# Optimization experiments

Measured on AMD Instinct MI355X. Metric: run time of the kernel, lower is better.

Reference implementation:

```python
"""Hybrid parallel-branch backbone block for a latent diffusion / flow-matching generator.

Inputs:
  x     (BATCH, SEQ, D_MODEL)      noisy latent tokens on a GRID_W-wide grid (row = t // GRID_W, col = t % GRID_W)
  c     (BATCH, D_MODEL)           per-sample conditioning (timestep + pooled condition)
  ctx   (BATCH, CTX_LEN, D_MODEL)  context tokens (un-noised prefix, no positions)
  c_ctx (D_MODEL,)                 learned modulation vector for the context tokens
  plus per-layer weights stacked along a leading DEPTH axis.
Output:
  (BATCH, SEQ, D_MODEL) latent stream after DEPTH layers.

Each layer: sandwich RMSNorm + adaLN modulation, ONE combined input projection whose columns are
partitioned among three parallel mixers (A: dense GQA with QK-RMSNorm + 2-D axial rotary, B: differential
attention, C: windowed GQA with a learned sink logit), each branch multiplied by its own SiLU gate path,
projected to D_MODEL, merged by per-channel sigmoid gates computed from the input, then one output
projection. Context tokens go through the same weights (modulated by c_ctx) and read only context keys;
latent queries read their latent keys plus all context keys in one softmax.
"""
import math
import jax, jax.numpy as jnp
from jax import lax
import numpy as np

D_MODEL = 1024
BATCH = 16
SEQ = 2048
DEPTH = 4

GRID_W = 64
CTX_LEN = 256
HEAD_DIM = 64
QBLK = 128
WINDOW = 128
ROPE_THETA = 10000.0
ROPE_PAIRS = HEAD_DIM // 4
EPS = 1e-6
SUBLN_EPS = 1e-5
ATTN_SCALE = HEAD_DIM ** -0.5

A_HEADS = D_MODEL // 128
A_KV = A_HEADS // 4
A_G = A_HEADS // A_KV
A_W = A_HEADS * HEAD_DIM
A_KVW = A_KV * HEAD_DIM
B_HEADS = D_MODEL // 256
B_W = B_HEADS * 2 * HEAD_DIM
C_HEADS = D_MODEL // 128
C_KV = C_HEADS // 4
C_G = C_HEADS // C_KV
C_W = C_HEADS * HEAD_DIM
C_KVW = C_KV * HEAD_DIM

IN_SIZES = (A_W, A_KVW, A_KVW, A_W,
            B_W, B_W, B_W, B_W,
            C_W, C_KVW, C_KVW, C_W)
IN_WIDTH = sum(IN_SIZES)


def rmsnorm(x, g, eps=EPS):
    xf = x.astype(jnp.float32)
    y = xf * lax.rsqrt(jnp.mean(xf * xf, axis=-1, keepdims=True) + eps)
    return (y * g.astype(jnp.float32)).astype(x.dtype)


def axial_rope_tables(rows, dtype):
    row = jnp.repeat(jnp.arange(rows), GRID_W).astype(jnp.float32)
    col = jnp.tile(jnp.arange(GRID_W), rows).astype(jnp.float32)
    freqs = ROPE_THETA ** (-jnp.arange(ROPE_PAIRS, dtype=jnp.float32) / ROPE_PAIRS)
    ang_r = row[:, None] * freqs
    ang_c = col[:, None] * freqs
    ang = jnp.concatenate([ang_r, ang_r, ang_c, ang_c], axis=-1)
    return jnp.cos(ang).astype(dtype), jnp.sin(ang).astype(dtype)


def rope(x, cos, sin):
    xs = x.reshape(x.shape[:-1] + (2, 2, ROPE_PAIRS))
    rot = jnp.concatenate([-xs[..., 1:, :], xs[..., :1, :]], axis=-2).reshape(x.shape)
    return x * cos[:, None, :] + rot * sin[:, None, :]


def project(h, w_in, qn_g, kn_g, cos, sin):
    """Single combined projection, partitioned among the three mixers. cos=None -> no positions (context)."""
    B, T, _ = h.shape
    idx = [int(v) for v in np.cumsum(IN_SIZES)[:-1]]
    qa, ka, va, ga, qb, kb, vb, gb, qc, kc, vc, gc = jnp.split(h @ w_in, idx, axis=-1)
    qa = rmsnorm(qa.reshape(B, T, A_HEADS, HEAD_DIM), qn_g)
    ka = rmsnorm(ka.reshape(B, T, A_KV, HEAD_DIM), kn_g)
    qb = qb.reshape(B, T, 2 * B_HEADS, HEAD_DIM)
    kb = kb.reshape(B, T, 2 * B_HEADS, HEAD_DIM)
    qc = qc.reshape(B, T, C_HEADS, HEAD_DIM)
    kc = kc.reshape(B, T, C_KV, HEAD_DIM)
    if cos is not None:
        qa, ka, qb, kb, qc, kc = [rope(t, cos, sin) for t in (qa, ka, qb, kb, qc, kc)]
    return (qa.reshape(B, T, A_KV, A_G, HEAD_DIM), ka, va.reshape(B, T, A_KV, HEAD_DIM), ga,
            qb.reshape(B, T, B_HEADS, 2, HEAD_DIM), kb.reshape(B, T, B_HEADS, 2, HEAD_DIM),
            vb.reshape(B, T, B_HEADS, 2 * HEAD_DIM), gb,
            qc.reshape(B, T, C_KV, C_G, HEAD_DIM), kc, vc.reshape(B, T, C_KV, HEAD_DIM), gc)


def gqa_attend(q, k, v, sink=None):
    s = jnp.einsum('bqkgd,btkd->bkgqt', q, k).astype(jnp.float32) * ATTN_SCALE
    if sink is not None:
        kvh, g = q.shape[2], q.shape[3]
        col = jnp.broadcast_to(sink.reshape(kvh, g)[None, :, :, None, None].astype(jnp.float32),
                               s.shape[:-1] + (1,))
        p = jax.nn.softmax(jnp.concatenate([s, col], axis=-1), axis=-1)[..., :-1]
    else:
        p = jax.nn.softmax(s, axis=-1)
    return jnp.einsum('bkgqt,btkd->bqkgd', p.astype(v.dtype), v)


def diff_attend(q, k, v, lam):
    s = jnp.einsum('bqhcd,bthcd->bhcqt', q, k).astype(jnp.float32) * ATTN_SCALE
    p = jax.nn.softmax(s, axis=-1)
    a = p[:, :, 0] - lam * p[:, :, 1]
    return jnp.einsum('bhqt,bthe->bqhe', a.astype(v.dtype), v)


def diff_post(o, g, lam_init):
    B, T = o.shape[:2]
    return (rmsnorm(o, g, SUBLN_EPS) * (1.0 - lam_init)).reshape(B, T, B_W)


def query_blocked(fn, q):
    B, S = q.shape[:2]
    nblk = S // QBLK
    qb = jnp.moveaxis(q.reshape((B, nblk, QBLK) + q.shape[2:]), 1, 0)
    ob = lax.map(fn, qb)
    return jnp.moveaxis(ob, 0, 1).reshape((B, S) + ob.shape[3:])


def window_attend(q, k, v, kc, vc, sink):
    """Latent queries: one softmax over all context keys + latent keys with |i-j| <= WINDOW + sink logit.
    q (B, S, KV, G, d); k, v (B, S, KV, d); kc, vc (B, C, KV, d); sink (C_HEADS,)."""
    B, S = q.shape[:2]
    nblk = S // QBLK
    ncx = kc.shape[1]

    def band(t):
        tp = jnp.pad(t, ((0, 0), (QBLK, QBLK), (0, 0), (0, 0))).reshape((B, nblk + 2, QBLK) + t.shape[2:])
        return jnp.moveaxis(jnp.concatenate([tp[:, :-2], tp[:, 1:-1], tp[:, 2:]], axis=2), 1, 0)

    qpos = jnp.arange(S).reshape(nblk, QBLK)
    kpos = (jnp.arange(nblk)[:, None] - 1) * QBLK + jnp.arange(3 * QBLK)[None, :]
    mask = ((jnp.abs(qpos[:, :, None] - kpos[:, None, :]) <= WINDOW)
            & (kpos >= 0)[:, None, :] & (kpos < S)[:, None, :])
    qb = jnp.moveaxis(q.reshape((B, nblk, QBLK) + q.shape[2:]), 1, 0)
    sink_l = sink.reshape(C_KV, C_G).astype(jnp.float32)

    def f(args):
        qblk, kblk, vblk, mblk = args
        s_loc = jnp.einsum('bqkgd,btkd->bkgqt', qblk, kblk).astype(jnp.float32) * ATTN_SCALE
        s_loc = jnp.where(mblk[None, None, None], s_loc, -jnp.inf)
        s_ctx = jnp.einsum('bqkgd,btkd->bkgqt', qblk, kc).astype(jnp.float32) * ATTN_SCALE
        col = jnp.broadcast_to(sink_l[None, :, :, None, None], s_ctx.shape[:-1] + (1,))
        p = jax.nn.softmax(jnp.concatenate([s_ctx, s_loc, col], axis=-1), axis=-1)
        p_ctx = p[..., :ncx].astype(v.dtype)
        p_loc = p[..., ncx:-1].astype(v.dtype)
        return (jnp.einsum('bkgqt,btkd->bqkgd', p_ctx, vc)
                + jnp.einsum('bkgqt,btkd->bqkgd', p_loc, vblk))

    ob = lax.map(f, (qb, band(k), band(v), mask))
    return jnp.moveaxis(ob, 0, 1).reshape((B, S) + ob.shape[3:])


def merge_out(h, oa, ob, oc, ga, gb, gc, w_br_a, w_br_b, w_br_c, w_mg, b_mg, w_out):
    B, T, _ = h.shape
    pa = (oa.reshape(B, T, A_W) * jax.nn.silu(ga)) @ w_br_a
    pb = (ob * jax.nn.silu(gb)) @ w_br_b
    pc = (oc.reshape(B, T, C_W) * jax.nn.silu(gc)) @ w_br_c
    g_a, g_b, g_c = jnp.split(jax.nn.sigmoid(h @ w_mg + b_mg), 3, axis=-1)
    return (g_a * pa + g_b * pb + g_c * pc) @ w_out


def setup_inputs(seed: int = 0) -> dict:
    key = jax.random.key(seed)
    ks = jax.random.split(key, 24)
    f32 = jnp.float32
    n = lambda k, shape, s: jax.random.normal(k, shape, f32) * s
    D = D_MODEL
    return {
        "x": n(ks[0], (BATCH, SEQ, D), 1.0),
        "c": n(ks[1], (BATCH, D), 1.0),
        "ctx": n(ks[2], (BATCH, CTX_LEN, D), 1.0),
        "c_ctx": n(ks[3], (D,), 1.0),
        "w_ada": n(ks[4], (DEPTH, D, 3 * D), 0.5 * D ** -0.5),
        "b_ada": n(ks[5], (DEPTH, 3 * D), 0.02),
        "g_pre": 1.0 + n(ks[6], (DEPTH, D), 0.02),
        "g_post": 1.0 + n(ks[7], (DEPTH, D), 0.02),
        "w_in": n(ks[8], (DEPTH, D, IN_WIDTH), D ** -0.5),
        "q_norm": 1.0 + n(ks[9], (DEPTH, HEAD_DIM), 0.02),
        "k_norm": 1.0 + n(ks[10], (DEPTH, HEAD_DIM), 0.02),
        "lam_q1": n(ks[11], (DEPTH, HEAD_DIM), 0.1),
        "lam_k1": n(ks[12], (DEPTH, HEAD_DIM), 0.1),
        "lam_q2": n(ks[13], (DEPTH, HEAD_DIM), 0.1),
        "lam_k2": n(ks[14], (DEPTH, HEAD_DIM), 0.1),
        "subln": 1.0 + n(ks[15], (DEPTH, 2 * HEAD_DIM), 0.02),
        "sink": n(ks[16], (DEPTH, C_HEADS), 0.5),
        "w_br_a": n(ks[17], (DEPTH, A_W, D), A_W ** -0.5),
        "w_br_b": n(ks[18], (DEPTH, B_W, D), B_W ** -0.5),
        "w_br_c": n(ks[19], (DEPTH, C_W, D), C_W ** -0.5),
        "w_mg": n(ks[20], (DEPTH, D, 3 * D), D ** -0.5),
        "b_mg": n(ks[21], (DEPTH, 3 * D), 0.1),
        "w_out": n(ks[22], (DEPTH, D, D), D ** -0.5),
    }


def reference(x, c, ctx, c_ctx, w_ada, b_ada, g_pre, g_post, w_in, q_norm, k_norm,
              lam_q1, lam_k1, lam_q2, lam_k2, subln, sink, w_br_a, w_br_b, w_br_c,
              w_mg, b_mg, w_out):
    S = x.shape[1]
    ROWS = S // GRID_W
    cos, sin = axial_rope_tables(ROWS, x.dtype)
    sc = jax.nn.silu(c)
    scc = jax.nn.silu(c_ctx)
    cx = ctx
    for l in range(DEPTH):
        last = l == DEPTH - 1
        shift, scale, gate = jnp.split(sc @ w_ada[l] + b_ada[l], 3, axis=-1)
        shift_c, scale_c, gate_c = jnp.split(scc @ w_ada[l] + b_ada[l], 3, axis=-1)
        h = rmsnorm(x, g_pre[l]) * (1.0 + scale[:, None]) + shift[:, None]
        hc = rmsnorm(cx, g_pre[l]) * (1.0 + scale_c) + shift_c
        (qa, ka, va, ga, qb, kb, vb, gb, qc, kc, vc, gc) = project(h, w_in[l], q_norm[l], k_norm[l], cos, sin)
        (cqa, cka, cva, cga, cqb, ckb, cvb, cgb, cqc, ckc, cvc, cgc) = project(hc, w_in[l], q_norm[l], k_norm[l], None, None)
        lam_init = 0.8 - 0.6 * math.exp(-0.3 * l)
        lam = (jnp.exp(jnp.sum(lam_q1[l].astype(jnp.float32) * lam_k1[l].astype(jnp.float32)))
               - jnp.exp(jnp.sum(lam_q2[l].astype(jnp.float32) * lam_k2[l].astype(jnp.float32)))
               + lam_init)
        ka_all = jnp.concatenate([cka, ka], axis=1)
        va_all = jnp.concatenate([cva, va], axis=1)
        kb_all = jnp.concatenate([ckb, kb], axis=1)
        vb_all = jnp.concatenate([cvb, vb], axis=1)
        oa = query_blocked(lambda qblk: gqa_attend(qblk, ka_all, va_all), qa)
        ob = diff_post(query_blocked(lambda qblk: diff_attend(qblk, kb_all, vb_all, lam), qb), subln[l], lam_init)
        oc = window_attend(qc, kc, vc, ckc, cvc, sink[l])
        y = merge_out(h, oa, ob, oc, ga, gb, gc, w_br_a[l], w_br_b[l], w_br_c[l], w_mg[l], b_mg[l], w_out[l])
        if not last:
            coa = gqa_attend(cqa, cka, cva)
            cob = diff_post(diff_attend(cqb, ckb, cvb, lam), subln[l], lam_init)
            coc = gqa_attend(cqc, ckc, cvc, sink[l])
            yc = merge_out(hc, coa, cob, coc, cga, cgb, cgc, w_br_a[l], w_br_b[l], w_br_c[l], w_mg[l], b_mg[l], w_out[l])
            cx = cx + gate_c * rmsnorm(yc, g_post[l])
        x = x + gate[:, None] * rmsnorm(y, g_post[l])
    return x
```

## Files before the change

### kernel.hip

```cpp
#include <hip/hip_runtime.h>
#include <hip/hip_cooperative_groups.h>
#include <cstdio>
#include <cstdint>
namespace cg = cooperative_groups;

typedef unsigned short bf16_t;
typedef short bf16x8 __attribute__((ext_vector_type(8)));
typedef float f32x16 __attribute__((ext_vector_type(16)));
typedef unsigned u32x4 __attribute__((ext_vector_type(4)));
typedef float f32x4 __attribute__((ext_vector_type(4)));
typedef unsigned u32x2 __attribute__((ext_vector_type(2)));

constexpr int NB = 16, SEQ = 2048, CTXL = 256, TT = 2304, DM = 1024, NLAY = 4, INW = 4608, N1 = 7680;
constexpr int CB = 8, NTC = CB * TT;
constexpr int LDS_BYTES = 147456;
constexpr int NTHR = 512;
constexpr int LROW = 144;
constexpr float LOG2E = 1.4426950408889634f;

#define MFMA(a, b, c) __builtin_amdgcn_mfma_f32_32x32x16_bf16((a), (b), (c), 0, 0, 0)

constexpr size_t al256(size_t x) { return (x + 255) & ~(size_t)255; }
constexpr size_t OFF_W1T = 0;
constexpr size_t OFF_WBRT = OFF_W1T + al256((size_t)NLAY * N1 * DM * 2);
// ... 308 lines not shown
__device__ __forceinline__ int panel_of(int pi) { return pi < 64 ? (pi >> 3) * 9 + 1 + (pi & 7) : (pi - 64) * 9; }
__device__ __forceinline__ unsigned panel_want(int mt, int inst) { return 4u * (unsigned)(inst + 1) - ((inst > 3 && (mt % 9) == 0) ? 4u : 0u); }
template <bool HOIST>
__device__ __forceinline__ void norm_rows(const Params& p, int chunk, int layer, int row_begin, int row_end, int row_step) {
    const int tid = opaque_tid(), lane = tid & 63, wave = tid >> 6;
    float4 gq[4], ga[4], sh[4];
    auto load_vecs = [&](int mr) {
        if (layer >= 0) {
            const float* gate = p.MOD() + ((size_t)layer * 17 + mr) * 3072 + 2048;
            const float* gp = p.g_post + layer * DM;
#pragma unroll
            for (int i = 0; i < 4; i++) { const int e = i * 256 + lane * 4; const float4 g = *(const float4*)(gate + e), q = *(const float4*)(gp + e);
                gq[i] = make_float4(g.x * q.x, g.y * q.y, g.z * q.z, g.w * q.w); }
        }
        if (layer < NLAY - 1) {
            const int nl = layer + 1;
            const float* md = p.MOD() + ((size_t)nl * 17 + mr) * 3072;
            const float* gpre = p.g_pre + nl * DM;
#pragma unroll
            for (int i = 0; i < 4; i++) { const int e = i * 256 + lane * 4; const float4 s4 = *(const float4*)(md + e), scl = *(const float4*)(md + 1024 + e), g = *(const float4*)(gpre + e);
                ga[i] = make_float4(g.x * (1.f + scl.x), g.y * (1.f + scl.y), g.z * (1.f + scl.z), g.w * (1.f + scl.w)); sh[i] = s4; }
        }
    };
    if (HOIST) { const int bl0 = row_begin / TT, t0 = row_begin - bl0 * TT; load_vecs(t0 < CTXL ? 16 : chunk * CB + bl0); }
    for (int row = row_begin + wave; row < row_end; row += row_step) {
        const int bl = row / TT, t = row - bl * TT, b = chunk * CB + bl;
        const bool isctx = t < CTXL;
        if (layer == NLAY - 1 && isctx) continue;
        const float* xin; float* xst; int mr;
        if (isctx) { const size_t o = ((size_t)b * CTXL + t) * DM; xin = (layer <= 0 ? p.ctx : (const float*)p.CX()) + o; xst = p.CX() + o; mr = 16; }
        else { const size_t o = ((size_t)b * SEQ + (t - CTXL)) * DM; xin = (layer <= 0 ? p.x : (const float*)p.out) + o; xst = p.out + o; mr = b; }
        if (!HOIST) load_vecs(mr);
        float4 xv[4];
#pragma unroll
        for (int i = 0; i < 4; i++) xv[i] = *(const float4*)(xin + i * 256 + lane * 4);
        if (layer >= 0) {
            const bf16_t* yr = (const bf16_t*)p.Y() + (size_t)row * DM;
            float4 yv[4]; float ss = 0.f;
#pragma unroll
            for (int i = 0; i < 4; i++) { const uint2 w = *(const uint2*)(yr + i * 256 + lane * 4); yv[i] = make_float4(bflo(w.x), bfhi(w.x), bflo(w.y), bfhi(w.y));
                ss += yv[i].x * yv[i].x + yv[i].y * yv[i].y + yv[i].z * yv[i].z + yv[i].w * yv[i].w; }
            ss = wave_sum(ss);
            const float rstd = rsqrtf(ss * (1.f / DM) + 1e-6f);
#pragma unroll
            for (int i = 0; i < 4; i++) {
                const int e = i * 256 + lane * 4;
                xv[i].x += gq[i].x * (yv[i].x * rstd); xv[i].y += gq[i].y * (yv[i].y * rstd);
                xv[i].z += gq[i].z * (yv[i].z * rstd); xv[i].w += gq[i].w * (yv[i].w * rstd);
                *(float4*)(xst + e) = xv[i];
            }
        }
        if (layer < NLAY - 1) {
            float ss = 0.f;
#pragma unroll
            for (int i = 0; i < 4; i++) ss += xv[i].x * xv[i].x + xv[i].y * xv[i].y + xv[i].z * xv[i].z + xv[i].w * xv[i].w;
            ss = wave_sum(ss);
            const float rstd = rsqrtf(ss * (1.f / DM) + 1e-6f);
#pragma unroll
            for (int i = 0; i < 4; i++) {
                const int e = i * 256 + lane * 4;
                const float h0 = xv[i].x * rstd * ga[i].x + sh[i].x, h1 = xv[i].y * rstd * ga[i].y + sh[i].y;
                const float h2 = xv[i].z * rstd * ga[i].z + sh[i].z, h3 = xv[i].w * rstd * ga[i].w + sh[i].w;
                *(uint2*)(p.H() + (size_t)row * DM + e) = make_uint2(pk2(h0, h1), pk2(h2, h3));
            }
        }
    }
}
__device__ __forceinline__ void phase_norm(const Params& p, int chunk, int layer) {
    norm_rows<false>(p, chunk, layer, blockIdx.x * 8, NTC, gridDim.x * 8);
}
__device__ __forceinline__ void phase_norm_ticketed(const Params& p, int chunk, int layer, int inst, volatile LAS unsigned* bst) {
    for (;;) {
        __syncthreads();
        if (threadIdx.x == 0) {
            const unsigned tk = xb_add(&p.BAR()[G23_TK2], 1u) - 544u * (unsigned)inst;
            if (tk < 288u && !(layer == NLAY - 1 && ((int)(tk >> 2) % 9) == 0)) {
                unsigned* pc = &p.BAR()[G23_PC2(tk >> 2)];
                const unsigned want = panel_want((int)(tk >> 2), inst);
                XB_SPIN_SLOW(xb_ld(pc) < want, p.BAR());
                __builtin_amdgcn_fence(__ATOMIC_ACQUIRE, "agent");
                asm volatile("s_waitcnt vmcnt(0)" ::: "memory");
            }
            bst[2] = tk;
        }
        __syncthreads();
        const unsigned it = (unsigned)__builtin_amdgcn_readfirstlane((int)bst[2]);
        if (it >= 288u) break;
        norm_rows<true>(p, chunk, layer, (int)it * 64, (int)it * 64 + 64, 8);
    }
}

__device__ __forceinline__ int lds_byte(int r, int c) {
    const int st = (r >> 4) * 2 + (c >> 5), rr = r & 15, cc = c & 31, ob = rr * 64 + cc * 2;
    return st * 1024 + (ob ^ (((ob >> 9) & 1) << 5));
}
__device__ __forceinline__ void stage_rc(int b, int& R, int& C) {
    const int st = b / 1024, sb = b % 1024, swz = sb ^ (((sb >> 9) & 1) << 5);
    R = (st >> 1) * 16 + swz / 64; C = (st & 1) * 32 + (swz % 64) / 2;
}
struct NoHook { __device__ __forceinline__ void operator()(int, f32x4 (&)[2][2][4][2]) const {} };
template <int LDA, int LDB, int KSEG = 0, class Hook = NoHook>
__device__ __forceinline__ void gemm256(const bf16_t* __restrict__ A, const bf16_t* __restrict__ Bt, const int K, const int brow, const int bcol,
                                        f32x4 (&acc)[2][2][4][2], LAS unsigned char* lds, const size_t segA = 0, const size_t segB = 0, const Hook hook = Hook()) {
    constexpr int BK = 64, HALF = 128, HTB = HALF * BK * 2;
    const int tid = opaque_tid(), wid = __builtin_amdgcn_readfirstlane(tid >> 6), lane = tid & 63, wr = wid >> 2, wc = wid & 3, fr = lane & 15, fq = lane >> 4;
    unsigned voffA[2], voffB[2];
#pragma unroll
    for (int i = 0; i < 2; ++i) { int R, C; stage_rc(tid * 16 + i * 8192, R, C); voffA[i] = (unsigned)(R * LDA + C) * 2u; voffB[i] = (unsigned)(R * LDB + C) * 2u; }
    const size_t kstep = (size_t)(BK * 2);
    const size_t hstepA = (size_t)HALF * LDA * 2, hstepB = (size_t)HALF * LDB * 2;
    const unsigned ldsw = (unsigned)wid * 1024u;
    const int aoff = lds_byte(wr * 64 + fr, fq * 8), boff = lds_byte(wc * 32 + fr, fq * 8);
    const char* cA = (const char*)(A + (size_t)brow * LDA);
    const char* cB = (const char*)(Bt + (size_t)bcol * LDB);
    auto pA = [&](int T) -> const char* { return KSEG ? cA + (size_t)(T / (KSEG ? KSEG : 1)) * segA + (size_t)(T % (KSEG ? KSEG : 1)) * kstep : cA + (size_t)T * kstep; };
    auto pB = [&](int T) -> const char* { return KSEG ? cB + (size_t)(T / (KSEG ? KSEG : 1)) * segB + (size_t)(T % (KSEG ? KSEG : 1)) * kstep : cB + (size_t)T * kstep; };
#define SA(b, h) (((b) * 2 + (h)) * HTB)
#define SB(b, h) ((4 + (b) * 2 + (h)) * HTB)
#define STAGE(bufoff, gbase, voff) do { _Pragma("unroll") for (int _i = 0; _i < 2; ++_i) \
        __builtin_amdgcn_global_load_lds((const unsigned*)((const char*)(gbase) + voff[_i]), (LAS unsigned*)(lds + (bufoff) + ldsw + _i * 8192), 16, 0, 0); } while (0)
#define LDA(dst, b, h) do { _Pragma("unroll") for (int m = 0; m < 4; ++m) _Pragma("unroll") for (int k = 0; k < 2; ++k) dst[m][k] = *(const LAS bf16x8*)(lds + SA(b, h) + aoff + m * 2048 + k * 1024); } while (0)
#define LDB(dst, b, h) do { _Pragma("unroll") for (int n = 0; n < 2; ++n) _Pragma("unroll") for (int k = 0; k < 2; ++k) dst[n][k] = *(const LAS bf16x8*)(lds + SB(b, h) + boff + n * 2048 + k * 1024); } while (0)
#define MMA(ai, bj, At, Bx) do { __builtin_amdgcn_s_setprio(1); _Pragma("unroll") for (int m = 0; m < 4; ++m) _Pragma("unroll") for (int n = 0; n < 2; ++n) _Pragma("unroll") for (int k = 0; k < 2; ++k) \
      acc[ai][bj][m][n] = __builtin_amdgcn_mfma_f32_16x16x32_bf16(At[m][k], Bx[n][k], acc[ai][bj][m][n], 0, 0, 0); \
    __builtin_amdgcn_s_setprio(0); } while (0)
#define WAIT_V(n) asm volatile("s_waitcnt vmcnt(" #n ")" ::: "memory")
#define WAIT_L(n) asm volatile("s_waitcnt lgkmcnt(" #n ")" ::: "memory")
#define BAR __builtin_amdgcn_s_barrier()
#define SCHED __builtin_amdgcn_sched_barrier(0)
#pragma unroll
    for (int a = 0; a < 2; a++)
#pragma unroll
        for (int b = 0; b < 2; b++)
#pragma unroll
            for (int m = 0; m < 4; m++)
#pragma unroll
                for (int n = 0; n < 2; n++) acc[a][b][m][n] = (f32x4){0.f, 0.f, 0.f, 0.f};
    bf16x8 At[4][2], B0[2][2], B1[2][2];
    const int nt = K / BK;
    WAIT_V(0); WAIT_L(0);
    __syncthreads();
    STAGE(SB(0, 0), cB, voffB); STAGE(SA(0, 0), cA, voffA); STAGE(SB(0, 1), cB + hstepB, voffB); STAGE(SA(0, 1), cA + hstepA, voffA);
    if (wr == 1) BAR;
    WAIT_V(4); BAR;
    STAGE(SB(1, 0), pB(1), voffB); STAGE(SA(1, 0), pA(1), voffA); STAGE(SB(1, 1), pB(1) + hstepB, voffB);
    WAIT_V(6); BAR;
    for (int t = 0; t < nt - 2; t += 2) {
        if (KSEG && t > 0 && (t % (KSEG ? KSEG : 1)) == 0) hook(t / (KSEG ? KSEG : 1), acc);
        const char* a1 = pA(t + 1); const char* a2 = pA(t + 2); const char* a3 = pA(t + 3);
        const char* b2 = pB(t + 2); const char* b3 = pB(t + 3);
        LDB(B0, 0, 0); SCHED; LDA(At, 0, 0); STAGE(SA(1, 1), a1 + hstepA, voffA);
        WAIT_L(8); BAR; WAIT_L(0); MMA(0, 0, At, B0); BAR; SCHED;
        LDB(B1, 0, 1); STAGE(SB(0, 0), b2, voffB);
        BAR; WAIT_L(0); MMA(0, 1, At, B1); BAR;
        LDA(At, 0, 1); STAGE(SA(0, 0), a2, voffA);
        BAR; WAIT_L(0); MMA(1, 0, At, B0); BAR; SCHED;
        STAGE(SB(0, 1), b2 + hstepB, voffB);
        WAIT_V(6); BAR; MMA(1, 1, At, B1); BAR;
        LDB(B0, 1, 0); SCHED; LDA(At, 1, 0); STAGE(SA(0, 1), a2 + hstepA, voffA);
        WAIT_L(8); BAR; WAIT_L(0); MMA(0, 0, At, B0); BAR; SCHED;
        LDB(B1, 1, 1); STAGE(SB(1, 0), b3, voffB);
        BAR; WAIT_L(0); MMA(0, 1, At, B1); BAR;
        LDA(At, 1, 1); STAGE(SA(1, 0), a3, voffA);
        BAR; WAIT_L(0); MMA(1, 0, At, B0); BAR; SCHED;
        STAGE(SB(1, 1), b3 + hstepB, voffB);
        WAIT_V(6); BAR; MMA(1, 1, At, B1); BAR;
    }
    { LDB(B0, 0, 0); LDA(At, 0, 0); STAGE(SA(1, 1), pA(nt - 1) + hstepA, voffA);
      BAR; WAIT_L(0); MMA(0, 0, At, B0); BAR;
      LDB(B1, 0, 1); BAR; WAIT_L(0); MMA(0, 1, At, B1); BAR;
      LDA(At, 0, 1); WAIT_V(4); BAR; WAIT_L(0); MMA(1, 0, At, B0); MMA(1, 1, At, B1); BAR; }
    { LDB(B0, 1, 0); LDA(At, 1, 0); WAIT_V(2); BAR; WAIT_L(0); MMA(0, 0, At, B0); BAR;
      LDB(B1, 1, 1); WAIT_V(0); BAR; WAIT_L(0); MMA(0, 1, At, B1); BAR;
      LDA(At, 1, 1); BAR; WAIT_L(0); MMA(1, 0, At, B0); MMA(1, 1, At, B1); BAR; }
    if (wr == 0) BAR;
#undef SA
#undef SB
#undef STAGE
#undef LDA
#undef LDB
#undef MMA
#undef WAIT_V
#undef WAIT_L
#undef BAR
#undef SCHED
}

template <bool PERMF = false, class F>
__device__ __forceinline__ void epi_store_rows(LAS unsigned char* lds, int wid, int lane2, int fr, int fq, int wc, int mt, bf16_t* dbase, size_t dld, F getpk) {
    LAS unsigned char* reg = lds + wid * 9216;
#pragma unroll
    for (int bj = 0; bj < 2; bj++)
#pragma unroll
        for (int n = 0; n < 2; n++)
#pragma unroll
            for (int m = 0; m < 4; m++) *(LAS u32x2*)(reg + ((bj * 2 + n) * 16 + fr) * LROW + (PERMF ? fq * 32 + m * 8 : fq * 8 + m * 32)) = getpk(bj, n, m);
#pragma unroll
    for (int i = 0; i < 8; i++) {
        const int c = lane2 + 64 * i, row = c >> 3, ch = c & 7;
        const u32x4 w = *(const LAS u32x4*)(reg + row * LROW + ch * 16);
        const int tk2 = mt * 256 + (row >> 5) * 128 + wc * 32 + (row & 31);
        *(u32x4*)(dbase + (size_t)tk2 * dld + ch * 8) = w;
    }
}

__device__ __forceinline__ void phase_gemm1(const Params& p, int layer, LAS unsigned char* lds) {
    const int tid = opaque_tid(), wid = __builtin_amdgcn_readfirstlane(tid >> 6), wr = wid >> 2, wc = wid & 3;
    const bf16_t* Wt = p.W1t() + (size_t)layer * N1 * DM;
    const bool lastl = (layer == NLAY - 1);
    const int nslots = lastl ? (1920 + 48) : 6 * 48 * 8;
    for (int L = blockIdx.x; L < nslots; L += gridDim.x) {
        int mt, nt;
        if (lastl && L >= 1920) {
            const int c = L - 1920, cp = c / 6, k = c - cp * 6;
            mt = cp * 9; nt = (k < 2) ? 2 + k : 6 + k;
        } else {
            const int xc = L & 7, q = L >> 3, pidx = q / 48, w = q - pidx * 48, gp = pidx * 8 + xc;
            if (gp >= 45) continue;
            const int pmp = gp / 5, pnp = gp - pmp * 5;
            const int pr = pmp * 8 + (w & 7);
            mt = lastl ? (pr >> 3) * 9 + 1 + (pr & 7) : pr;
            nt = pnp * 6 + (w >> 3);
        }
        const bool isV = (nt == 3) || (nt == 10) || (nt == 11);
        f32x4 acc[2][2][4][2];
        if (isV) {
            gemm256<DM, DM>(p.H(), Wt, DM, mt * 256, nt * 256, acc, lds);
            const int tid2 = opaque_tid(), lane2 = tid2 & 63, fr = lane2 & 15, fq = lane2 >> 4;
            const int tok0 = mt * 256; const int bl = tok0 / TT, t0 = tok0 - bl * TT;
            const int ppos = 8 * (fq & 1) + 4 * (fq >> 1);
            LAS unsigned char* vreg = lds + wid * 2304;
#pragma unroll
            for (int bj = 0; bj < 2; bj++)
#pragma unroll
                for (int n = 0; n < 2; n++)
#pragma unroll
                    for (int ai = 0; ai < 2; ai++) {
#pragma unroll
                        for (int m = 0; m < 4; m++) {
                            const f32x4 v = acc[ai][bj][m][n];
                            *(LAS u32x2*)(vreg + fr * LROW + m * 32 + ppos * 2) = (u32x2){pk2(v[0], v[1]), pk2(v[2], v[3])};
                        }
#pragma unroll
                        for (int i = 0; i < 2; i++) {
                            const int c = lane2 + 64 * i, r = c >> 3, ch = c & 7;
                            const int vcr = wc * 32 + n * 16 + r;
                            bf16_t* dr;
                            if (nt == 3) dr = (bj == 0 ? p.VtA() : p.VtC()) + ((size_t)(bl * 2 + (vcr >> 6)) * 64 + (vcr & 63)) * TT;
                            else { const int vc = (nt - 10) * 256 + bj * 128 + vcr; dr = p.VtB() + ((size_t)(bl * 4 + (vc >> 7)) * 128 + (vc & 127)) * TT; }
                            *(u32x4*)(dr + t0 + ai * 128 + wr * 64 + ch * 8) = *(const LAS u32x4*)(vreg + r * LROW + ch * 16);
                        }
                    }
        } else {
            gemm256<DM, DM>(Wt, p.H(), DM, nt * 256, mt * 256, acc, lds);
            const int tid2 = opaque_tid(), lane2 = tid2 & 63, fr = lane2 & 15, fq = lane2 >> 4;
#pragma unroll
            for (int ai = 0; ai < 2; ai++) {
                const int col0 = nb2ob(nt * 2 + ai) * 128 + wr * 64;
                int type;
                if (col0 < 512) type = 0; else if (col0 < 640) type = 1; else if (col0 < 1280) type = 3; else if (col0 < 2304) type = 2;
                else if (col0 < 3328) type = 3; else if (col0 < 3968) type = 2; else if (col0 < 4608) type = 3; else type = 4;
#pragma unroll
                for (int bj = 0; bj < 2; bj++)
#pragma unroll
                    for (int n = 0; n < 2; n++) {
                        const int tk = mt * 256 + bj * 128 + wc * 32 + n * 16 + fr;
                        const int bl = tk / TT, t = tk - bl * TT;
                        float v[4][4];
#pragma unroll
                        for (int m = 0; m < 4; m++)
#pragma unroll
                            for (int j = 0; j < 4; j++) v[m][j] = acc[ai][bj][m][n][j];
                        if (type <= 1) {
                            float ss = 0.f;
#pragma unroll
                            for (int m = 0; m < 4; m++)
#pragma unroll
                                for (int j = 0; j < 4; j++) ss += v[m][j] * v[m][j];
                            ss += __shfl_xor(ss, 16); ss += __shfl_xor(ss, 32);
                            const float rstd = rsqrtf(ss * (1.f / 64.f) + 1e-6f);
                            const float* gn = (type == 0 ? p.q_norm : p.k_norm) + layer * 64;
#pragma unroll
                            for (int m = 0; m < 4; m++) {
                                const float4 g4 = *(const float4*)(gn + m * 16 + fq * 4);
                                v[m][0] *= rstd * g4.x; v[m][1] *= rstd * g4.y; v[m][2] *= rstd * g4.z; v[m][3] *= rstd * g4.w;
                            }
                        }
                        if (type <= 2 && t >= CTXL) {
                            const int pos = t - CTXL;
#pragma unroll
                            for (int ax = 0; ax < 2; ax++) {
                                const int pp = (ax == 0) ? (pos >> 6) : (pos & 63);
                                const float4* rp = (const float4*)(p.ROPE() + (size_t)(pp * 16 + fq * 4) * 2);
                                const float4 c01 = rp[0], c23 = rp[1];
                                const float cs[4] = {c01.x, c01.z, c23.x, c23.z}, sn[4] = {c01.y, c01.w, c23.y, c23.w};
#pragma unroll
                                for (int j = 0; j < 4; j++) {
                                    const float x1 = v[2 * ax][j], x2 = v[2 * ax + 1][j];
                                    v[2 * ax][j] = x1 * cs[j] - x2 * sn[j];
                                    v[2 * ax + 1][j] = x2 * cs[j] + x1 * sn[j];
                                }
                            }
                        }
                        if (type == 3) {
#pragma unroll
                            for (int m = 0; m < 4; m++)
#pragma unroll
                                for (int j = 0; j < 4; j++) v[m][j] = silu_f(v[m][j]);
                        }
                        if (type == 4) {
                            const float* bm = p.b_mg + layer * 3072 + (col0 - INW);
#pragma unroll
                            for (int m = 0; m < 4; m++) {
                                const float4 b4 = *(const float4*)(bm + m * 16 + fq * 4);
                                v[m][0] = fmaxf(sigmoid_f(v[m][0] + b4.x), 5.96e-8f); v[m][1] = fmaxf(sigmoid_f(v[m][1] + b4.y), 5.96e-8f);
                                v[m][2] = fmaxf(sigmoid_f(v[m][2] + b4.z), 5.96e-8f); v[m][3] = fmaxf(sigmoid_f(v[m][3] + b4.w), 5.96e-8f);
                            }
                        }
                        if (type == 4) {
                            LAS unsigned char* srow = lds + wid * 9216 + ((bj * 2 + n) * 16 + fr) * 80 + fq * 4;
#pragma unroll
                            for (int m = 0; m < 4; m++) {
                                const unsigned q0 = (unsigned)fmaxf(__builtin_rintf(v[m][0] * 255.f), 1.f), q1 = (unsigned)fmaxf(__builtin_rintf(v[m][1] * 255.f), 1.f);
                                const unsigned q2 = (unsigned)fmaxf(__builtin_rintf(v[m][2] * 255.f), 1.f), q3 = (unsigned)fmaxf(__builtin_rintf(v[m][3] * 255.f), 1.f);
                                *(LAS unsigned*)(srow + m * 16) = q0 | (q1 << 8) | (q2 << 16) | (q3 << 24);
                            }
                        } else {
                        LAS unsigned char* srow = lds + wid * 9216 + ((bj * 2 + n) * 16 + fr) * LROW + fq * 8;
#pragma unroll
                        for (int m = 0; m < 4; m++)
                            *(LAS u32x2*)(srow + m * 32) = (u32x2){pk2(v[m][0], v[m][1]), pk2(v[m][2], v[m][3])};
                        }
                    }
                if (type == 4) {
                    unsigned char* dbase = (unsigned char*)p.G() + (col0 - INW);
#pragma unroll
                    for (int i = 0; i < 4; i++) {
                        const int c = lane2 + 64 * i, row = c >> 2, ch = c & 3;
                        const u32x4 w = *(const LAS u32x4*)(lds + wid * 9216 + row * 80 + ch * 16);
                        const int tk2 = mt * 256 + (row >> 5) * 128 + wc * 32 + (row & 31);
                        *(u32x4*)(dbase + (size_t)tk2 * 3072 + ch * 16) = w;
                    }
                } else {
                    bf16_t* dbase = p.PROJ() + col0;
                    const size_t dld = INW;
#pragma unroll
                    for (int i = 0; i < 8; i++) {
                        const int c = lane2 + 64 * i, row = c >> 3, ch = c & 7;
                        const u32x4 w = *(const LAS u32x4*)(lds + wid * 9216 + row * LROW + ch * 16);
                        const int tk2 = mt * 256 + (row >> 5) * 128 + wc * 32 + (row & 31);
                        *(u32x4*)(dbase + (size_t)tk2 * dld + ch * 8) = w;
                    }
                }
            }
        }
    }
}

template <int DV>
__device__ __forceinline__ void attn_tile(const unsigned char* Kl, const unsigned char* Vl, const bf16x8 (&qf)[4], f32x16 (&O)[DV / 32], float& m, float& l,
                                          int l31, int hh, bool domask, int qpos, int kpos0) {
    const float SL2 = 0.125f * LOG2E;
    const float THR = 8.f;
    f32x16 S[2];
#pragma unroll
    for (int sub = 0; sub < 2; sub++)
#pragma unroll
        for (int r = 0; r < 16; r++) S[sub][r] = 0.f;
#pragma unroll
    for (int kk = 0; kk < 4; kk++)
#pragma unroll
        for (int sub = 0; sub < 2; sub++) {
            const bf16x8 kf = *(const bf16x8*)(Kl + (sub * 32 + l31) * LROW + kk * 32 + hh * 16);
            S[sub] = MFMA(kf, qf[kk], S[sub]);
        }
    if (domask) {
#pragma unroll
        for (int sub = 0; sub < 2; sub++)
#pragma unroll
            for (int r = 0; r < 16; r++) {
                const int d = qpos - (kpos0 + sub * 32 + (r & 3) + 8 * (r >> 2) + 4 * hh);
                S[sub][r] = (d <= 128 && d >= -128) ? S[sub][r] : -1e30f;
            }
    }
    float mx = S[0][0];
#pragma unroll
    for (int sub = 0; sub < 2; sub++)
#pragma unroll
        for (int r = 0; r < 16; r++) mx = fmaxf(mx, S[sub][r]);
    mx = fmaxf(mx, __shfl_xor(mx, 32));
    const float mxs = mx * SL2;
    if (__any(mxs > m + THR)) {
        const float mnew = fmaxf(m, mxs);
        const float alpha = __builtin_amdgcn_exp2f(m - mnew);
        m = mnew; l *= alpha;
#pragma unroll
        for (int dt = 0; dt < DV / 32; dt++)
#pragma unroll
            for (int r = 0; r < 16; r++) O[dt][r] *= alpha;
    }
    float ps = 0.f;
#pragma unroll
    for (int sub = 0; sub < 2; sub++)
#pragma unroll
        for (int r = 0; r < 16; r++) { S[sub][r] = __builtin_amdgcn_exp2f(__builtin_fmaf(S[sub][r], SL2, -m)); ps += S[sub][r]; }
    l += ps;
    bf16x8 pb[2][2];
#pragma unroll
    for (int sub = 0; sub < 2; sub++)
#pragma unroll
        for (int s = 0; s < 2; s++) {
            u32x4 cv;
            cv[0] = pk2(S[sub][8 * s + 0], S[sub][8 * s + 1]); cv[1] = pk2(S[sub][8 * s + 2], S[sub][8 * s + 3]);
            cv[2] = pk2(S[sub][8 * s + 4], S[sub][8 * s + 5]); cv[3] = pk2(S[sub][8 * s + 6], S[sub][8 * s + 7]);
            pb[sub][s] = __builtin_bit_cast(bf16x8, cv);
        }
#pragma unroll
    for (int sub = 0; sub < 2; sub++)
#pragma unroll
        for (int s = 0; s < 2; s++)
#pragma unroll
            for (int dt = 0; dt < DV / 32; dt++) {
                const bf16x8 vf = *(const bf16x8*)(Vl + (dt * 32 + l31) * LROW + (sub * 4 + s * 2 + hh) * 16);
                O[dt] = MFMA(vf, pb[sub][s], O[dt]);
            }
}

template <bool DIFF>
__device__ __forceinline__ void attn_unit(const Params& p, int layer, int mode, int bl, int hidx, int qblk, bool isctx, unsigned char* lds) {
    constexpr int DV = DIFF ? 128 : 64;
    constexpr int NKM = DIFF ? 2 : 1;
    constexpr int KBYTES = NKM * 9216, VBYTES = DV * LROW, BUFB = KBYTES + VBYTES;
    const int tid = opaque_tid(), lane = tid & 63, wave = __builtin_amdgcn_readfirstlane(tid >> 6), l31 = lane & 31, hh = lane >> 5;
    int qcol, kcol, gcol, ucol, tq, head = 0, cm = 0, qs = 0;
    const bf16_t* vt;
    int qpos;
    if (DIFF) {
        cm = wave & 1; qs = wave >> 1;
        qcol = 1280 + hidx * 128 + cm * 64; kcol = 1792 + hidx * 128; gcol = 2816 + hidx * 128; ucol = NTC * 512 + hidx * 128;
        vt = p.VtB() + (size_t)(bl * 4 + hidx) * 128 * TT;
        qpos = qblk * 128 + qs * 32 + l31;
        tq = bl * TT + (isctx ? 0 : CTXL) + qpos;
    } else {
        head = hidx * 4 + (wave & 3);
        qpos = qblk * 64 + (wave >> 2) * 32 + l31;
        if (mode == 0) { qcol = head * 64; kcol = 512 + hidx * 64; gcol = 768 + head * 64; ucol = head * 64; vt = p.VtA() + (size_t)(bl * 2 + hidx) * 64 * TT; }
        else { qcol = 3328 + head * 64; kcol = 3840 + hidx * 64; gcol = 4096 + head * 64; ucol = 2 * NTC * 512 + head * 64; vt = p.VtC() + (size_t)(bl * 2 + hidx) * 64 * TT; }
        tq = bl * TT + (isctx ? 0 : CTXL) + qpos;
    }
    const bool win = (!DIFF) && (mode == 2) && !isctx;
    int n2, start2;
    if (isctx) { n2 = 0; start2 = 0; }
    else if (win) { const int q0 = qblk * 64; int lo = q0 - 128; if (lo < 0) lo = 0; int hi = q0 + 192; if (hi > SEQ) hi = SEQ; n2 = (hi - lo) >> 6; start2 = CTXL + lo; }
    else { n2 = 32; start2 = CTXL; }
    const int ntile = 4 + n2;

    const bf16_t* kp = p.PROJ() + (size_t)(bl * TT) * INW + kcol;
    const int lr = tid >> 3, lc = tid & 7;
    u32x4 kr[NKM], vr[DV / 64];
    bf16x8 qf[4];
    {
        unsigned char* qreg = lds + 73728 + wave * 4608;
        const int tqb = tq - l31;
#pragma unroll
        for (int i = 0; i < 4; i++) {
            const int c = lane + 64 * i, row = c >> 3, ch = c & 7;
            *(u32x4*)(qreg + row * LROW + ch * 16) = *(const u32x4*)(p.PROJ() + (size_t)(tqb + row) * INW + qcol + ch * 8);
        }
#pragma unroll
        for (int kk = 0; kk < 4; kk++) qf[kk] = *(const bf16x8*)(qreg + l31 * LROW + kk * 32 + hh * 16);
    }
    f32x16 O[DV / 32];
#pragma unroll
    for (int dt = 0; dt < DV / 32; dt++)
#pragma unroll
        for (int r = 0; r < 16; r++) O[dt][r] = 0.f;
    float m = -1e30f, l = 0.f;

    {
        const int t0 = 0;
#pragma unroll
        for (int i = 0; i < NKM; i++) kr[i] = *(const u32x4*)(kp + (size_t)(t0 + lr) * INW + i * 64 + lc * 8);
#pragma unroll
        for (int i = 0; i < DV / 64; i++) vr[i] = *(const u32x4*)(vt + (size_t)(lr + i * 64) * TT + t0 + lc * 8);
    }
    __syncthreads();
    {
        unsigned char* wb = lds + lr * LROW + lc * 16;
#pragma unroll
        for (int i = 0; i < NKM; i++) *(u32x4*)(wb + i * 9216) = kr[i];
#pragma unroll
        for (int i = 0; i < DV / 64; i++) *(u32x4*)(wb + KBYTES + i * 64 * LROW) = vr[i];
    }
    __syncthreads();
    for (int it = 0; it < ntile; it++) {
        const unsigned char* cur = lds + (it & 1) * BUFB;
        const bool more = (it + 1 < ntile);
        if (more) {
            const int t0 = (it + 1 < 4) ? (it + 1) * 64 : start2 + (it + 1 - 4) * 64;
#pragma unroll
            for (int i = 0; i < NKM; i++) kr[i] = *(const u32x4*)(kp + (size_t)(t0 + lr) * INW + i * 64 + lc * 8);
#pragma unroll
            for (int i = 0; i < DV / 64; i++) vr[i] = *(const u32x4*)(vt + (size_t)(lr + i * 64) * TT + t0 + lc * 8);
        }
        const int tcur = (it < 4) ? it * 64 : start2 + (it - 4) * 64;
        const int rel = (tcur - CTXL) - (DIFF ? 0 : (qblk * 64 + (wave >> 2) * 32));
        attn_tile<DV>(cur + cm * 9216, cur + KBYTES, qf, O, m, l, l31, hh, win && (it >= 4) && (rel < -97 || rel > 65), qpos, tcur - CTXL);
        if (more) {
            unsigned char* wb = lds + ((it + 1) & 1) * BUFB + lr * LROW + lc * 16;
#pragma unroll
            for (int i = 0; i < NKM; i++) *(u32x4*)(wb + i * 9216) = kr[i];
#pragma unroll
            for (int i = 0; i < DV / 64; i++) *(u32x4*)(wb + KBYTES + i * 64 * LROW) = vr[i];
        }
        __syncthreads();
    }
    float lt = l + __shfl_xor(l, 32);
    if (DIFF) {
        const float inv = 1.f / lt;
        float* xb = (float*)lds + qs * 128 * 32;
        if (cm == 1) {
#pragma unroll
            for (int dt = 0; dt < DV / 32; dt++)
#pragma unroll
                for (int r = 0; r < 16; r++) xb[(dt * 32 + (r & 3) + 8 * (r >> 2) + 4 * hh) * 32 + l31] = O[dt][r] * inv;
        }
        __syncthreads();
        if (cm == 0) {
            const float lam = p.LAM()[layer];
            const float om = 1.f - lam_init_of(layer);
            float ss = 0.f;
#pragma unroll
            for (int dt = 0; dt < DV / 32; dt++)
#pragma unroll
                for (int r = 0; r < 16; r++) {
                    const float o = O[dt][r] * inv - lam * xb[(dt * 32 + (r & 3) + 8 * (r >> 2) + 4 * hh) * 32 + l31];
                    O[dt][r] = o; ss += o * o;
                }
            ss += __shfl_xor(ss, 32);
            const float rstd = rsqrtf(ss * (1.f / 128.f) + 1e-5f) * om;
            unsigned char* sreg = lds + 65536 + wave * 9216;
            constexpr int RS = DV * 2 + 16, CPR = DV / 8;
            const int lane_e = opaque_tid() & 63;
            const int tqb = tq - l31;
#pragma unroll
            for (int i = 0; i < DV / 16; i++) {
                const int c = lane_e + 64 * i, row = c / CPR, ch = c % CPR;
                *(u32x4*)(sreg + row * RS + ch * 16) = *(const u32x4*)(p.PROJ() + (size_t)(tqb + row) * INW + gcol + ch * 8);
            }
#pragma unroll
            for (int dt = 0; dt < DV / 32; dt++)
#pragma unroll
                for (int rg = 0; rg < 4; rg++) {
                    const int d0 = dt * 32 + rg * 8 + hh * 4;
                    const float4 sg = *(const float4*)(p.subln + layer * 128 + d0);
                    u32x2* sp = (u32x2*)(sreg + l31 * RS + d0 * 2);
                    const u32x2 gw = *sp;
                    const float o0 = O[dt][rg * 4 + 0] * rstd * sg.x * bflo(gw[0]), o1 = O[dt][rg * 4 + 1] * rstd * sg.y * bfhi(gw[0]);
                    const float o2 = O[dt][rg * 4 + 2] * rstd * sg.z * bflo(gw[1]), o3 = O[dt][rg * 4 + 3] * rstd * sg.w * bfhi(gw[1]);
                    *sp = (u32x2){pk2(o0, o1), pk2(o2, o3)};
                }
#pragma unroll
            for (int i = 0; i < DV / 16; i++) {
                const int c = lane_e + 64 * i, row = c / CPR, ch = c % CPR;
                *(u32x4*)(p.U() + (size_t)(tqb + row) * 512 + ucol + ch * 8) = *(const u32x4*)(sreg + row * RS + ch * 16);
            }
        }
    } else {
        float a = 1.f;
        if (mode == 2) {
            const float s2 = p.sink[layer * 8 + head] * LOG2E;
            const float mf = fmaxf(m, s2);
            a = __builtin_amdgcn_exp2f(m - mf);
            lt = lt * a + __builtin_amdgcn_exp2f(s2 - mf);
        }
        const float inv = a / lt;
        unsigned char* sreg = lds + 65536 + wave * 9216;
        constexpr int RS = DV * 2 + 16, CPR = DV / 8;
        const int lane_e = opaque_tid() & 63;
        const int tqb = tq - l31;
#pragma unroll
        for (int i = 0; i < DV / 16; i++) {
            const int c = lane_e + 64 * i, row = c / CPR, ch = c % CPR;
            *(u32x4*)(sreg + row * RS + ch * 16) = *(const u32x4*)(p.PROJ() + (size_t)(tqb + row) * INW + gcol + ch * 8);
        }
#pragma unroll
        for (int dt = 0; dt < DV / 32; dt++)
#pragma unroll
            for (int rg = 0; rg < 4; rg++) {
                const int d0 = dt * 32 + rg * 8 + hh * 4;
                u32x2* sp = (u32x2*)(sreg + l31 * RS + d0 * 2);
                const u32x2 gw = *sp;
                const float o0 = O[dt][rg * 4 + 0] * inv * bflo(gw[0]), o1 = O[dt][rg * 4 + 1] * inv * bfhi(gw[0]);
                const float o2 = O[dt][rg * 4 + 2] * inv * bflo(gw[1]), o3 = O[dt][rg * 4 + 3] * inv * bfhi(gw[1]);
                *sp = (u32x2){pk2(o0, o1), pk2(o2, o3)};
            }
#pragma unroll
        for (int i = 0; i < DV / 16; i++) {
            const int c = lane_e + 64 * i, row = c / CPR, ch = c % CPR;
            *(u32x4*)(p.U() + (size_t)(tqb + row) * 512 + ucol + ch * 8) = *(const u32x4*)(sreg + row * RS + ch * 16);
        }
    }
}

__device__ __forceinline__ void phase_attn(const Params& p, int layer, unsigned char* lds) {
    const int nunits = 1536 + ((layer < NLAY - 1) ? 192 : 0);
    for (int u = blockIdx.x; u < nunits; u += gridDim.x) {
        int mode, bl, hidx, qb; bool isctx;
        if (u < 512) { const int x = u & 7, rest = u >> 3; qb = rest & 15; const int combo = (rest >> 4) * 8 + x; mode = 1; bl = combo >> 2; hidx = combo & 3; isctx = false; }
        else if (u < 1536) { const int u2 = (u - 512) & 511; const int x = u2 & 7, rest = u2 >> 3; qb = rest & 31; const int combo = (rest >> 5) * 8 + x;
            mode = (u < 1024) ? 0 : 2; bl = combo >> 1; hidx = combo & 1; isctx = false; }
        else if (u < 1600) { const int u2 = u - 1536; qb = u2 & 1; const int combo = u2 >> 1; mode = 1; bl = combo >> 2; hidx = combo & 3; isctx = true; }
        else { const int u2 = (u - 1600) & 63; qb = u2 & 3; const int combo = u2 >> 2; mode = (u < 1664) ? 0 : 2; bl = combo >> 1; hidx = combo & 1; isctx = true; }
        __syncthreads();
        if (mode == 1) attn_unit<true>(p, layer, mode, bl, hidx, qb, isctx, lds);
        else attn_unit<false>(p, layer, mode, bl, hidx, qb, isctx, lds);
    }
}

__device__ __forceinline__ float ub(unsigned w, int j) { return (float)((w >> (8 * j)) & 0xffu); }
struct GateHook {
    const unsigned char* G; int tok0, feat0;
    __device__ __forceinline__ void operator()(int seg, f32x4 (&acc)[2][2][4][2]) const {
        const int tid2 = opaque_tid(), lane2 = tid2 & 63, wid2 = __builtin_amdgcn_readfirstlane(tid2 >> 6), wr = wid2 >> 2, wc = wid2 & 3, fr = lane2 & 15, fq = lane2 >> 4;
#pragma unroll
        for (int bj = 0; bj < 2; bj++)
#pragma unroll
            for (int n = 0; n < 2; n++) {
                const int tk = tok0 + bj * 128 + wc * 32 + n * 16 + fr;
                const unsigned char* gprev = G + (size_t)tk * 3072 + (seg - 1) * 1024 + feat0 + wr * 64 + fq * 16;
#pragma unroll
                for (int ai = 0; ai < 2; ai++) {
                    const u32x4 gp = *(const u32x4*)(gprev + ai * 128), gn = *(const u32x4*)(gprev + 1024 + ai * 128);
#pragma unroll
                    for (int m = 0; m < 4; m++) {
                        f32x4& v = acc[ai][bj][m][n];
                        v[0] *= ub(gp[m], 0) * __builtin_amdgcn_rcpf(ub(gn[m], 0)); v[1] *= ub(gp[m], 1) * __builtin_amdgcn_rcpf(ub(gn[m], 1));
                        v[2] *= ub(gp[m], 2) * __builtin_amdgcn_rcpf(ub(gn[m], 2)); v[3] *= ub(gp[m], 3) * __builtin_amdgcn_rcpf(ub(gn[m], 3));
                    }
                }
            }
    }
};

__device__ __forceinline__ void phase_gemm2(const Params& p, int layer, LAS unsigned char* lds) {
    const int tid = opaque_tid(), wid = __builtin_amdgcn_readfirstlane(tid >> 6), wr = wid >> 2, wc = wid & 3;
    const int ntiles = (layer == NLAY - 1) ? 256 : 288;
    for (int L = blockIdx.x; L < ntiles; L += gridDim.x) {
        const int mt = panel_of(L >> 2), nt = L & 3;
        f32x4 acc[2][2][4][2];
        GateHook hk; hk.G = (const unsigned char*)p.G(); hk.tok0 = mt * 256; hk.feat0 = nt * 256;
        gemm256<512, 512, 8, GateHook>(p.Wbrt() + (size_t)(layer * 3) * DM * 512, p.U(), 1536, nt * 256, mt * 256, acc, lds,
                                       (size_t)DM * 512 * 2, (size_t)NTC * 512 * 2, hk);
        const int tid2 = opaque_tid(), lane2 = tid2 & 63, fr = lane2 & 15, fq = lane2 >> 4;
#pragma unroll
        for (int ai = 0; ai < 2; ai++) {
            const int f0 = nt * 256 + ai * 128 + wr * 64;
            epi_store_rows<true>(lds, wid, lane2, fr, fq, wc, mt, p.Mb() + f0, DM, [&](int bj, int n, int m) -> u32x2 {
                const int tk = mt * 256 + bj * 128 + wc * 32 + n * 16 + fr;
                const unsigned gw = *(const unsigned*)((const unsigned char*)p.G() + (size_t)tk * 3072 + 2048 + f0 + fq * 16 + m * 4);
                const f32x4 v = acc[ai][bj][m][n] * (1.f / 255.f);
                return (u32x2){pk2(v[0] * ub(gw, 0), v[1] * ub(gw, 1)), pk2(v[2] * ub(gw, 2), v[3] * ub(gw, 3))};
            });
        }
        asm volatile("s_waitcnt vmcnt(0)" ::: "memory");
        __syncthreads();
        if (threadIdx.x == 0) {
            __builtin_amdgcn_fence(__ATOMIC_RELEASE, "agent");
            asm volatile("s_waitcnt vmcnt(0)" ::: "memory");
            xb_add(&p.BAR()[G23_PC(mt)], 1u);
        }
    }
}

__device__ __forceinline__ void phase_gemm3(const Params& p, int layer, int inst, LAS unsigned char* lds, volatile LAS unsigned* bst) {
    const int tid = opaque_tid(), wid = __builtin_amdgcn_readfirstlane(tid >> 6), wr = wid >> 2, wc = wid & 3;
    const unsigned nvalid = (layer == NLAY - 1) ? 256u : 288u;
    for (;;) {
        __syncthreads();
        if (threadIdx.x == 0) {
            const unsigned tk = xb_add(&p.BAR()[G23_TK], 1u) - (544u * (unsigned)inst - (inst > 3 ? 32u : 0u));
            if (tk < nvalid) {
                const int pmt = panel_of((int)(tk >> 2));
                unsigned* pc = &p.BAR()[G23_PC(pmt)];
                const unsigned want = panel_want(pmt, inst);
                XB_SPIN_SLOW(xb_ld(pc) < want, p.BAR());
                __builtin_amdgcn_fence(__ATOMIC_ACQUIRE, "agent");
                asm volatile("s_waitcnt vmcnt(0)" ::: "memory");
            }
            bst[2] = tk;
        }
        __syncthreads();
        const unsigned L = (unsigned)__builtin_amdgcn_readfirstlane((int)bst[2]);
        if (L >= nvalid) break;
        const int mt = panel_of((int)(L >> 2)), nt = (int)(L & 3u);
        f32x4 acc[2][2][4][2];
        gemm256<DM, DM>(p.Woutt() + (size_t)layer * DM * DM, p.Mb(), DM, nt * 256, mt * 256, acc, lds);
        const int tid2 = opaque_tid(), lane2 = tid2 & 63, fr = lane2 & 15, fq = lane2 >> 4;
#pragma unroll
        for (int ai = 0; ai < 2; ai++)
            epi_store_rows(lds, wid, lane2, fr, fq, wc, mt, (bf16_t*)p.Y() + nt * 256 + ai * 128 + wr * 64, DM, [&](int bj, int n, int m) -> u32x2 {
                const f32x4 v = acc[ai][bj][m][n];
                return (u32x2){pk2(v[0], v[1]), pk2(v[2], v[3])};
            });
        asm volatile("s_waitcnt vmcnt(0)" ::: "memory");
        __syncthreads();
        if (threadIdx.x == 0) {
            __builtin_amdgcn_fence(__ATOMIC_RELEASE, "agent");
            asm volatile("s_waitcnt vmcnt(0)" ::: "memory");
            xb_add(&p.BAR()[G23_PC2(mt)], 1u);
        }
    }
}

__global__ void __launch_bounds__(512, 2) fwd_kernel(Params p) {
    extern __shared__ __attribute__((aligned(16))) unsigned char lds[];
    cg::grid_group grid = cg::this_grid();
    volatile LAS unsigned* bst = (volatile LAS unsigned*)((LAS unsigned char*)lds + LDS_BYTES);
    if (threadIdx.x == 0) { bst[0] = 0u; bst[1] = 0u; }
    __syncthreads();
    (void)xcd_barrier_post(p.BAR(), bst);
    phase_pro_a(p, lds);
    grid.sync();
    phase_pro_b(p);
    xcd_barrier(p.BAR(), bst);
    for (int chunk = 0; chunk < NB / CB; chunk++) {
        phase_norm(p, chunk, -1);
        xcd_barrier(p.BAR(), bst);
        for (int layer = 0; layer < NLAY; layer++) {
            phase_gemm1(p, layer, (LAS unsigned char*)lds);
            xcd_barrier(p.BAR(), bst);
            phase_attn(p, layer, lds);
            xcd_barrier(p.BAR(), bst);
            phase_gemm2(p, layer, (LAS unsigned char*)lds);
            phase_gemm3(p, layer, chunk * NLAY + layer, (LAS unsigned char*)lds, bst);
            phase_norm_ticketed(p, chunk, layer, chunk * NLAY + layer, bst);
            xcd_barrier(p.BAR(), bst);
        }
    }
}

extern "C" void kernel_launch(void* const* d_in, const int* in_sizes, int n_in, void* d_out, int out_size, void* d_ws, size_t ws_size, hipStream_t stream) {
    static int grid_blocks = 0;
    if (!grid_blocks) {
        int dev = 0, cus = 0, per_cu = 0;
        hipGetDevice(&dev);
        hipDeviceGetAttribute(&cus, hipDeviceAttributeMultiprocessorCount, dev);
        hipFuncSetAttribute((const void*)fwd_kernel, hipFuncAttributeMaxDynamicSharedMemorySize, LDS_BYTES + 16);
        hipOccupancyMaxActiveBlocksPerMultiprocessor(&per_cu, (const void*)fwd_kernel, NTHR, LDS_BYTES + 16);
        if (per_cu < 1) per_cu = 1;
        if (per_cu > 1) per_cu = 1;
        grid_blocks = cus * per_cu;
    }
    Params p{};
    const float* const* in = (const float* const*)d_in;
    p.x = in[0]; p.c = in[1]; p.ctx = in[2]; p.c_ctx = in[3]; p.w_ada = in[4]; p.b_ada = in[5]; p.g_pre = in[6]; p.g_post = in[7];
    p.w_in = in[8]; p.q_norm = in[9]; p.k_norm = in[10]; p.lam_q1 = in[11]; p.lam_k1 = in[12]; p.lam_q2 = in[13]; p.lam_k2 = in[14];
    p.subln = in[15]; p.sink = in[16]; p.w_br_a = in[17]; p.w_br_b = in[18]; p.w_br_c = in[19]; p.w_mg = in[20]; p.b_mg = in[21]; p.w_out = in[22];
    p.out = (float*)d_out;
    p.ws = (unsigned char*)d_ws;
    if (WS_END > ws_size) { fprintf(stderr, "kernel_launch: workspace too small: need %zu, have %zu\n", (size_t)WS_END, ws_size); return; }
    hipMemsetAsync((unsigned char*)d_ws + OFF_BAR, 0, ALL_BAR_WORDS * 4, stream);
    void* args[] = {&p};
    hipError_t e = hipLaunchCooperativeKernel((void*)fwd_kernel, dim3(grid_blocks), dim3(NTHR), args, LDS_BYTES + 16, stream);
    if (e != hipSuccess) fprintf(stderr, "cooperative launch failed: %s (grid %d)\n", hipGetErrorString(e), grid_blocks);
}
```

Before: 6.920 ms.

## Fold softmax scale into Q projection and use lazy-rescale online softmax for GQA

Pre-multiplies the A and C query columns by the attention scale times log2(e) in the projection epilogue, so the attention inner loop can skip its scale multiply. Adds a GQA-only attention tile that seeds the QK MFMA accumulator with the negated running max, which folds the max subtraction into the matrix op. It rescales O and l only when the tile max rises above the running max by more than a threshold. Also inserts compiler memory barriers in the diff-attention epilogue copy loops to limit reordering. In exchange, unnormalized exponents can grow up to 2^8 before a rescale, which risks bf16 precision loss in P and changes numerics slightly.

```diff
diff --git a/kernel.hip b/kernel.hip
--- a/kernel.hip
+++ b/kernel.hip
@@ -634,6 +634,12 @@
                                 }
                             }
                         }
+                        if (col0 < 512 || (col0 >= 3328 && col0 < 3840)) {
+#pragma unroll
+                            for (int m = 0; m < 4; m++)
+#pragma unroll
+                                for (int j = 0; j < 4; j++) v[m][j] *= 0.125f * LOG2E;
+                        }
                         if (type == 3) {
 #pragma unroll
                             for (int m = 0; m < 4; m++)
@@ -756,6 +762,75 @@
                 const bf16x8 vf = *(const bf16x8*)(Vl + (dt * 32 + l31) * LROW + (sub * 4 + s * 2 + hh) * 16);
                 O[dt] = MFMA(vf, pb[sub][s], O[dt]);
             }
+}
+
+template <int DV>
+__device__ __forceinline__ void attn_tile_rel(const unsigned char* Kl, const unsigned char* Vl, const bf16x8 (&qf)[4], f32x16 (&O)[DV / 32], float& m, float& l, f32x16& NEGM,
+                                              bool first, int l31, int hh, bool domask, int qpos, int kpos0) {
+    const float THR = 8.f;
+    f32x16 S[2];
+#pragma unroll
+    for (int sub = 0; sub < 2; sub++) {
+        const bf16x8 kf = *(const bf16x8*)(Kl + (sub * 32 + l31) * LROW + hh * 16);
+        S[sub] = MFMA(kf, qf[0], NEGM);
+    }
+#pragma unroll
+    for (int kk = 1; kk < 4; kk++)
+#pragma unroll
+        for (int sub = 0; sub < 2; sub++) {
+            const bf16x8 kf = *(const bf16x8*)(Kl + (sub * 32 + l31) * LROW + kk * 32 + hh * 16);
+            S[sub] = MFMA(kf, qf[kk], S[sub]);
+        }
+    if (domask) {
+#pragma unroll
+        for (int sub = 0; sub < 2; sub++)
+#pragma unroll
+            for (int r = 0; r < 16; r++) {
+                const int d = qpos - (kpos0 + sub * 32 + (r & 3) + 8 * (r >> 2) + 4 * hh);
+                S[sub][r] = (d <= 128 && d >= -128) ? S[sub][r] : -1e30f;
+            }
+    }
+    float mx = S[0][0];
+#pragma unroll
+    for (int sub = 0; sub < 2; sub++)
+#pragma unroll
+        for (int r = 0; r < 16; r++) mx = fmaxf(mx, S[sub][r]);
+    mx = fmaxf(mx, __shfl_xor(mx, 32));
+    if (first || __any(mx > THR)) {
+        const float d = first ? mx : fmaxf(mx, 0.f);
+        const float alpha = __builtin_amdgcn_exp2f(-d);
+        m += d; l *= alpha;
+#pragma unroll
+        for (int dt = 0; dt < DV / 32; dt++)
+#pragma unroll
+            for (int r = 0; r < 16; r++) O[dt][r] *= alpha;
+#pragma unroll
+        for (int r = 0; r < 16; r++) NEGM[r] -= d;
+#pragma unroll
+        for (int sub = 0; sub < 2; sub++)
+#pragma unroll
+            for (int r = 0; r < 16; r++) S[sub][r] -= d;
+    }
+    float ps = 0.f;
+#pragma unroll
+    for (int sub = 0; sub < 2; sub++)
+#pragma unroll
+        for (int r = 0; r < 16; r++) { S[sub][r] = __builtin_amdgcn_exp2f(S[sub][r]); ps += S[sub][r]; }
+    l += ps;
+#pragma unroll
+    for (int sub = 0; sub < 2; sub++)
+#pragma unroll
+        for (int s = 0; s < 2; s++) {
+            u32x4 cv;
+            cv[0] = pk2(S[sub][8 * s + 0], S[sub][8 * s + 1]); cv[1] = pk2(S[sub][8 * s + 2], S[sub][8 * s + 3]);
+            cv[2] = pk2(S[sub][8 * s + 4], S[sub][8 * s + 5]); cv[3] = pk2(S[sub][8 * s + 6], S[sub][8 * s + 7]);
+            const bf16x8 pb = __builtin_bit_cast(bf16x8, cv);
+#pragma unroll
+            for (int dt = 0; dt < DV / 32; dt++) {
+                const bf16x8 vf = *(const bf16x8*)(Vl + (dt * 32 + l31) * LROW + (sub * 4 + s * 2 + hh) * 16);
+                O[dt] = MFMA(vf, pb, O[dt]);
+            }
+        }
 }
 
 template <bool DIFF>
@@ -807,7 +882,10 @@
     for (int dt = 0; dt < DV / 32; dt++)
 #pragma unroll
         for (int r = 0; r < 16; r++) O[dt][r] = 0.f;
-    float m = -1e30f, l = 0.f;
+    float m = DIFF ? -1e30f : 0.f, l = 0.f;
+    f32x16 NEGM;
+#pragma unroll
+    for (int r = 0; r < 16; r++) NEGM[r] = 0.f;
 
     {
         const int t0 = 0;
@@ -837,7 +915,8 @@
         }
         const int tcur = (it < 4) ? it * 64 : start2 + (it - 4) * 64;
         const int rel = (tcur - CTXL) - (DIFF ? 0 : (qblk * 64 + (wave >> 2) * 32));
-        attn_tile<DV>(cur + cm * 9216, cur + KBYTES, qf, O, m, l, l31, hh, win && (it >= 4) && (rel < -97 || rel > 65), qpos, tcur - CTXL);
+        if (DIFF) attn_tile<DV>(cur + cm * 9216, cur + KBYTES, qf, O, m, l, l31, hh, false, qpos, tcur - CTXL);
+        else attn_tile_rel<DV>(cur, cur + KBYTES, qf, O, m, l, NEGM, it == 0, l31, hh, win && (it >= 4) && (rel < -97 || rel > 65), qpos, tcur - CTXL);
         if (more) {
             unsigned char* wb = lds + ((it + 1) & 1) * BUFB + lr * LROW + lc * 16;
 #pragma unroll
@@ -879,6 +958,7 @@
             for (int i = 0; i < DV / 16; i++) {
                 const int c = lane_e + 64 * i, row = c / CPR, ch = c % CPR;
                 *(u32x4*)(sreg + row * RS + ch * 16) = *(const u32x4*)(p.PROJ() + (size_t)(tqb + row) * INW + gcol + ch * 8);
+                if ((i & 1) == 1) asm volatile("" ::: "memory");
             }
 #pragma unroll
             for (int dt = 0; dt < DV / 32; dt++)
@@ -896,6 +976,7 @@
             for (int i = 0; i < DV / 16; i++) {
                 const int c = lane_e + 64 * i, row = c / CPR, ch = c % CPR;
                 *(u32x4*)(p.U() + (size_t)(tqb + row) * 512 + ucol + ch * 8) = *(const u32x4*)(sreg + row * RS + ch * 16);
+                if ((i & 1) == 1) asm volatile("" ::: "memory");
             }
         }
     } else {
```

After: 6.913 ms. No clear change (-0.1%).
